# Kernel tuning notes

Hardware: AMD Instinct MI355X
Metric: run time of the kernel (lower is better)

The kernel has to match this reference:

```python
import jax
import jax.numpy as jnp
from jax import lax

D_MODEL = 2048
BATCH = 2
SEQ = 8192
DEPTH = 2

GRID_W = 64
CTX_LEN = 256
HEAD_DIM = 128
ROPE_BASE = 10000.0
EPS = 1e-6
Q_BLOCK = 128
NEG = -1e30

A_HEADS = 8
A_KV_HEADS = 2
B_HEADS = 8
B_Q_RANK = 512
B_KV_RANK = 512
B_NOPE = 128
B_ROPE = 64
B_V = 128
C_HEADS = 8
C_KV_HEADS = 2
C_WINDOW = 128
D_HEADS = 8
NA_KH = 8
NA_KW = 16

A_IN = (A_HEADS + 2 * A_KV_HEADS) * HEAD_DIM
B_IN = B_Q_RANK + B_KV_RANK + B_ROPE
AB_IN = A_IN + B_IN
AB_MIX = A_HEADS * HEAD_DIM + B_HEADS * B_V
C_IN = (C_HEADS + 2 * C_KV_HEADS) * HEAD_DIM
D_IN = 3 * D_HEADS * HEAD_DIM
CD_IN = C_IN + D_IN
CD_MIX = (C_HEADS + D_HEADS) * HEAD_DIM
D_FF = -(-8 * D_MODEL // (3 * 256)) * 256
N_AB = (DEPTH + 1) // 2
N_CD = DEPTH // 2


def rmsnorm(x, g):
    xf = x.astype(jnp.float32)
    xf = xf * lax.rsqrt(jnp.mean(xf * xf, axis=-1, keepdims=True) + EPS)
    return (xf * g.astype(jnp.float32)).astype(x.dtype)


def modulate(n, shift, scale):
    return n * (1 + scale) + shift


def swiglu(u, wg, wu, wd):
    return (jax.nn.silu(u @ wg) * (u @ wu)) @ wd


def rope_2d(n_tok, dim, dtype):
    t = jnp.arange(n_tok, dtype=jnp.int32)
    row = (t // GRID_W).astype(jnp.float32)
    col = (t % GRID_W).astype(jnp.float32)
    half = dim // 2
    inv_freq = ROPE_BASE ** (-jnp.arange(0, half, 2, dtype=jnp.float32) / half)
    ar = row[:, None] * inv_freq[None, :]
    ac = col[:, None] * inv_freq[None, :]
    ang = jnp.concatenate([ar, ar, ac, ac], axis=-1)
    return jnp.cos(ang).astype(dtype), jnp.sin(ang).astype(dtype)


def apply_rope(x, cos, sin):
    x1, x2, x3, x4 = jnp.split(x, 4, axis=-1)
    rot = jnp.concatenate([-x2, x1, -x4, x3], axis=-1)
    return x * cos[:, None, :] + rot * sin[:, None, :]


def softmax_attend(q, k, v, scale):
    s = jnp.einsum('bqgrd,bkgd->bgrqk', q, k, preferred_element_type=jnp.float32) * scale
    p = jax.nn.softmax(s, axis=-1).astype(v.dtype)
    return jnp.einsum('bgrqk,bkgd->bqgrd', p, v)


def dense_blocked(q, k, v, scale):
    B, L = q.shape[:2]
    nb = L // Q_BLOCK
    qb = jnp.moveaxis(q.reshape((B, nb, Q_BLOCK) + q.shape[2:]), 1, 0)
    ob = lax.map(lambda qi: softmax_attend(qi, k, v, scale), qb)
    return jnp.moveaxis(ob, 0, 1).reshape((B, L) + ob.shape[3:])


def qkv_heads(p, n_q, n_kv, qn, kn):
    B, L = p.shape[:2]
    q, k, v = jnp.split(p, [n_q * HEAD_DIM, (n_q + n_kv) * HEAD_DIM], axis=-1)
    q = rmsnorm(q.reshape(B, L, n_q, HEAD_DIM), qn)
    k = rmsnorm(k.reshape(B, L, n_kv, HEAD_DIM), kn)
    return q, k, v.reshape(B, L, n_kv, HEAD_DIM)


def mixer_a(p_lat, p_ctx, qn, kn, cos, sin, need_ctx):
    B, L = p_lat.shape[:2]
    n_ctx = p_ctx.shape[1]
    R = A_HEADS // A_KV_HEADS
    scale = HEAD_DIM ** -0.5
    qc, kc, vc = qkv_heads(p_ctx, A_HEADS, A_KV_HEADS, qn, kn)
    ql, kl, vl = qkv_heads(p_lat, A_HEADS, A_KV_HEADS, qn, kn)
    ql = apply_rope(ql, cos, sin)
    kl = apply_rope(kl, cos, sin)
    k_all = jnp.concatenate([kc, kl], axis=1)
    v_all = jnp.concatenate([vc, vl], axis=1)
    o_lat = dense_blocked(ql.reshape(B, L, A_KV_HEADS, R, HEAD_DIM), k_all, v_all, scale).reshape(B, L, A_HEADS * HEAD_DIM)
    o_ctx = None
    if need_ctx:
        o_ctx = softmax_attend(qc.reshape(B, n_ctx, A_KV_HEADS, R, HEAD_DIM), kc, vc, scale).reshape(B, n_ctx, A_HEADS * HEAD_DIM)
    return o_lat, o_ctx


def mla_heads(p, qa_n, kva_n, w_uq, w_ukv, rope):
    B, L = p.shape[:2]
    cq, ckv, kr = jnp.split(p, [B_Q_RANK, B_Q_RANK + B_KV_RANK], axis=-1)
    q = (rmsnorm(cq, qa_n) @ w_uq).reshape(B, L, B_HEADS, B_NOPE + B_ROPE)
    kv = (rmsnorm(ckv, kva_n) @ w_ukv).reshape(B, L, B_HEADS, B_NOPE + B_V)
    q_nope, q_rope = jnp.split(q, [B_NOPE], axis=-1)
    k_nope, v = jnp.split(kv, [B_NOPE], axis=-1)
    kr = kr[:, :, None, :]
    if rope is not None:
        q_rope = apply_rope(q_rope, rope[0], rope[1])
        kr = apply_rope(kr, rope[0], rope[1])
    q = jnp.concatenate([q_nope, q_rope], axis=-1)[:, :, :, None, :]
    k = jnp.concatenate([k_nope, jnp.broadcast_to(kr, (B, L, B_HEADS, B_ROPE))], axis=-1)
    return q, k, v


def mixer_b(p_lat, p_ctx, qa_n, kva_n, w_uq, w_ukv, cos, sin, need_ctx):
    B, L = p_lat.shape[:2]
    n_ctx = p_ctx.shape[1]
    scale = (B_NOPE + B_ROPE) ** -0.5
    qc, kc, vc = mla_heads(p_ctx, qa_n, kva_n, w_uq, w_ukv, None)
    ql, kl, vl = mla_heads(p_lat, qa_n, kva_n, w_uq, w_ukv, (cos, sin))
    k_all = jnp.concatenate([kc, kl], axis=1)
    v_all = jnp.concatenate([vc, vl], axis=1)
    o_lat = dense_blocked(ql, k_all, v_all, scale).reshape(B, L, B_HEADS * B_V)
    o_ctx = None
    if need_ctx:
        o_ctx = softmax_attend(qc, kc, vc, scale).reshape(B, n_ctx, B_HEADS * B_V)
    return o_lat, o_ctx


def mixer_c(p_lat, p_ctx, qn, kn, sink, cos, sin, need_ctx):
    B, L = p_lat.shape[:2]
    n_ctx = p_ctx.shape[1]
    G, R = C_KV_HEADS, C_HEADS // C_KV_HEADS
    nb = L // Q_BLOCK
    scale = HEAD_DIM ** -0.5
    sink_gr = sink.reshape(G, R).astype(jnp.float32)
    qc, kc, vc = qkv_heads(p_ctx, C_HEADS, C_KV_HEADS, qn, kn)
    ql, kl, vl = qkv_heads(p_lat, C_HEADS, C_KV_HEADS, qn, kn)
    ql = apply_rope(ql, cos, sin)
    kl = apply_rope(kl, cos, sin)
    qb = ql.reshape(B, nb, Q_BLOCK, G, R, HEAD_DIM)

    def band(t):
        tp = jnp.pad(t, ((0, 0), (Q_BLOCK, Q_BLOCK), (0, 0), (0, 0)))
        tb = tp.reshape(B, nb + 2, Q_BLOCK, G, HEAD_DIM)
        return jnp.concatenate([tb[:, :-2], tb[:, 1:-1], tb[:, 2:]], axis=2)

    kb, vb = band(kl), band(vl)
    n_idx = jnp.arange(nb)[:, None, None]
    qpos = n_idx * Q_BLOCK + jnp.arange(Q_BLOCK)[None, :, None]
    kpos = (n_idx - 1) * Q_BLOCK + jnp.arange(3 * Q_BLOCK)[None, None, :]
    valid = (jnp.abs(kpos - qpos) <= C_WINDOW) & (kpos >= 0) & (kpos < L)
    s_win = jnp.einsum('bnqgrd,bnkgd->bngrqk', qb, kb, preferred_element_type=jnp.float32) * scale
    s_win = jnp.where(valid[None, :, None, None], s_win, NEG)
    s_ctx = jnp.einsum('bnqgrd,bkgd->bngrqk', qb, kc, preferred_element_type=jnp.float32) * scale
    s_sink = jnp.broadcast_to(sink_gr[None, None, :, :, None, None], s_ctx.shape[:-1] + (1,))
    p = jax.nn.softmax(jnp.concatenate([s_ctx, s_win, s_sink], axis=-1), axis=-1).astype(vb.dtype)
    o = (jnp.einsum('bngrqk,bkgd->bnqgrd', p[..., :n_ctx], vc)
         + jnp.einsum('bngrqk,bnkgd->bnqgrd', p[..., n_ctx:n_ctx + 3 * Q_BLOCK], vb))
    o_lat = o.reshape(B, L, C_HEADS * HEAD_DIM)
    o_ctx = None
    if need_ctx:
        qcg = qc.reshape(B, n_ctx, G, R, HEAD_DIM)
        s = jnp.einsum('bqgrd,bkgd->bgrqk', qcg, kc, preferred_element_type=jnp.float32) * scale
        s_sink_c = jnp.broadcast_to(sink_gr[None, :, :, None, None], s.shape[:-1] + (1,))
        pc = jax.nn.softmax(jnp.concatenate([s, s_sink_c], axis=-1), axis=-1)[..., :n_ctx].astype(vc.dtype)
        o_ctx = jnp.einsum('bgrqk,bkgd->bqgrd', pc, vc).reshape(B, n_ctx, C_HEADS * HEAD_DIM)
    return o_lat, o_ctx


def mixer_d(p_lat, p_ctx, qn, kn, rpb, need_ctx):
    B, L = p_lat.shape[:2]
    n_ctx = p_ctx.shape[1]
    rows = L // GRID_W
    kh = min(NA_KH, rows)
    scale = HEAD_DIM ** -0.5
    qc, kc, vc = qkv_heads(p_ctx, D_HEADS, D_HEADS, qn, kn)
    ql, kl, vl = qkv_heads(p_lat, D_HEADS, D_HEADS, qn, kn)
    grid = (B, rows, GRID_W, D_HEADS, HEAD_DIM)
    qg, kg, vg = ql.reshape(grid), kl.reshape(grid), vl.reshape(grid)
    cols = jnp.arange(GRID_W)
    col_start = jnp.clip(cols - NA_KW // 2, 0, GRID_W - NA_KW)
    col_idx = col_start[:, None] + jnp.arange(NA_KW)[None, :]
    bias_cols = rpb[:, :, col_idx - cols[:, None] + NA_KW - 1].astype(jnp.float32)

    def row_block(args):
        qr, r = args
        rs = jnp.clip(r - kh // 2, 0, rows - kh)
        kq = lax.dynamic_slice_in_dim(kg, rs, kh, axis=1)[:, :, col_idx]
        vq = lax.dynamic_slice_in_dim(vg, rs, kh, axis=1)[:, :, col_idx]
        s_nb = jnp.einsum('bchd,bicjhd->bhcij', qr, kq, preferred_element_type=jnp.float32) * scale
        di = rs + jnp.arange(kh) - r
        s_nb = s_nb + jnp.transpose(bias_cols[:, di + NA_KH - 1], (0, 2, 1, 3))[None]
        s_ctx = jnp.einsum('bchd,bkhd->bhck', qr, kc, preferred_element_type=jnp.float32) * scale
        s = jnp.concatenate([s_ctx, s_nb.reshape(B, D_HEADS, GRID_W, kh * NA_KW)], axis=-1)
        p = jax.nn.softmax(s, axis=-1).astype(vq.dtype)
        p_nb = p[..., n_ctx:].reshape(B, D_HEADS, GRID_W, kh, NA_KW)
        return (jnp.einsum('bhck,bkhd->bchd', p[..., :n_ctx], vc)
                + jnp.einsum('bhcij,bicjhd->bchd', p_nb, vq))

    o = lax.map(row_block, (jnp.moveaxis(qg, 1, 0), jnp.arange(rows)))
    o_lat = jnp.moveaxis(o, 0, 1).reshape(B, L, D_HEADS * HEAD_DIM)
    o_ctx = None
    if need_ctx:
        o_ctx = softmax_attend(qc[:, :, :, None, :], kc, vc, scale).reshape(B, n_ctx, D_HEADS * HEAD_DIM)
    return o_lat, o_ctx


def setup_inputs(seed: int = 0) -> dict:
    key = jax.random.key(seed)
    ks = iter(jax.random.split(key, 32))
    f32 = jnp.float32

    def nrm(shape, s=1.0):
        return jax.random.normal(next(ks), shape, f32) * s

    def gain(shape):
        return 1.0 + nrm(shape, 0.02)

    D = D_MODEL
    return {
        'x': nrm((BATCH, SEQ, D)),
        'c': nrm((BATCH, D)),
        'ctx': nrm((BATCH, CTX_LEN, D)),
        'c_ctx': nrm((D,)),
        'w_mod': nrm((DEPTH, D, 6 * D), D ** -0.5),
        'b_mod': nrm((DEPTH, 6 * D), 0.02),
        'g_mix_pre': gain((DEPTH, D)),
        'g_mix_post': gain((DEPTH, D)),
        'g_ffn_pre': gain((DEPTH, D)),
# ... rest of the reference not shown
```

## Files before the change

### kernel.hip

```cpp
#include <hip/hip_runtime.h>
#include <hip/hip_cooperative_groups.h>
#include <cstdio>
#include <cstdint>
namespace cg = cooperative_groups;
__device__ __forceinline__ int fresh_tid(int wave0) { int l; asm volatile("v_mbcnt_lo_u32_b32 %0, -1, 0\n\tv_mbcnt_hi_u32_b32 %0, -1, %0" : "=v"(l)); return wave0 * 64 + l; }
namespace pg8 {
#define PG8_LAS __attribute__((address_space(3)))
typedef unsigned short bf16_t;
typedef short bf16x8 __attribute__((ext_vector_type(8)));
typedef float f32x4 __attribute__((ext_vector_type(4)));
typedef unsigned u32x4 __attribute__((ext_vector_type(4)));
constexpr int BM = 256, BK = 64, HALF = 128, HTB = HALF * BK * 2  , STAGE_BYTES = 8 * HTB, NXCD = 8, WGM = 8;

__host__ __device__ __forceinline__ int lds_byte(int r, int c) { const int st = (r >> 4) * 2 + (c >> 5), rr = r & 15, cc = c & 31, ob = rr * 64 + cc * 2; return st * 1024 + (ob ^ (((ob >> 9) & 1) << 5)); }
__host__ __device__ __forceinline__ void stage_rc(int b, int& R, int& C) { const int st = b / 1024, sb = b % 1024, swz = sb ^ (((sb >> 9) & 1) << 5); R = (st >> 1) * 16 + swz / 64; C = (st & 1) * 32 + (swz % 64) / 2; }
__host__ __device__ __forceinline__ int perm32(int rho) { const int n = rho >> 4, i = rho & 15; return 8 * (i >> 2) + 4 * n + (i & 3); }

struct Unit { int pm, pn; };
struct Gemm { const bf16_t* A; const bf16_t* Bt; int M, N, K, lda, ldb, nNr; };
__host__ __device__ __forceinline__ Gemm mk_gemm(const bf16_t* A, const bf16_t* Bt, int M, int N, int K, int lda) { Gemm g; g.A = A; g.Bt = Bt; g.M = M; g.N = N; g.K = K; g.lda = lda; g.ldb = K; g.nNr = N / BM; return g; }

struct StaticOrder {
    int nM, nN, nwg, G, c;
    __host__ __device__ void init(int M, int N, int G_, int c_) { nM = M / BM; nN = N / BM; nwg = nM * nN; G = G_; c = c_; }
// ... 196 lines not shown
}
}
namespace att {
typedef unsigned short bf16;
typedef short bf16x8 __attribute__((ext_vector_type(8)));
typedef short s16x4 __attribute__((ext_vector_type(4)));
typedef float f32x16 __attribute__((ext_vector_type(16)));
typedef unsigned u32x4 __attribute__((ext_vector_type(4)));
constexpr int NW = 8, QBLK = 32, KVBLK = 64;
constexpr int SHM_V = KVBLK * 128 * 2;
#define SBAR() __builtin_amdgcn_sched_barrier(0)
__device__ __forceinline__ int crow(int r, int hi) { return (r & 3) + 8 * (r >> 2) + 4 * hi; }
__device__ __forceinline__ unsigned cvtpk(float lo, float hi) { unsigned r; asm volatile("v_cvt_pk_bf16_f32 %0, %1, %2" : "=v"(r) : "v"(lo), "v"(hi)); return r; }

struct Args {
  const bf16* Q; const bf16* K; const bf16* K2; const bf16* V; bf16* O;
  int ldq, ldk, ldk2, ldv, ldo;
  int NT, nctx, ctx_row0, lat_row0;
  float C, thr_raw;
  int qpos0, kpos0;
  float sink_l2;
  int r0, klo;
  const float* rpb; float inv_scale;
};

__device__ __forceinline__ void partialSM(f32x16& p0, f32x16& p1, float& m_reg, float& mn, float& alpha, const float C, const float thr_raw) {
  float pmax = p0[0];
#pragma unroll
  for (int r = 1; r < 16; ++r) pmax = fmaxf(pmax, p0[r]);
#pragma unroll
  for (int r = 0; r < 16; ++r) pmax = fmaxf(pmax, p1[r]);
  { auto rr = __builtin_amdgcn_permlane32_swap(__float_as_uint(pmax), __float_as_uint(pmax), false, false);
    pmax = fmaxf(__uint_as_float(rr[0]), __uint_as_float(rr[1])); }
  if (__builtin_expect(__all(pmax - m_reg <= thr_raw), 1)) { mn = m_reg; alpha = 1.f; }
  else { mn = fmaxf(m_reg, pmax); alpha = __builtin_amdgcn_exp2f((m_reg - mn) * C); m_reg = mn; }
  const float mnC = -mn * C;
#pragma unroll
  for (int r = 0; r < 16; ++r) p0[r] = fmaf(p0[r], C, mnC);
#pragma unroll
  for (int r = 0; r < 16; ++r) p1[r] = fmaf(p1[r], C, mnC);
#pragma unroll
  for (int r = 0; r < 16; ++r) p0[r] = __builtin_amdgcn_exp2f(p0[r]);
}
__device__ __forceinline__ void finishSM(f32x16& p0, f32x16& p1, float alpha, float& l_reg, bf16x8& pa0, bf16x8& pa1, bf16x8& pa2, bf16x8& pa3) {
#pragma unroll
  for (int r = 0; r < 16; ++r) p1[r] = __builtin_amdgcn_exp2f(p1[r]);
  float ps = 0;
#pragma unroll
  for (int r = 0; r < 16; ++r) ps += p0[r];
#pragma unroll
  for (int r = 0; r < 16; ++r) ps += p1[r];
  { auto rr = __builtin_amdgcn_permlane32_swap(__float_as_uint(ps), __float_as_uint(ps), false, false);
    ps = __uint_as_float(rr[0]) + __uint_as_float(rr[1]); }
  l_reg = l_reg * alpha + ps;
#define PK4(P, BASE, OUT) do { unsigned a0 = cvtpk(P[BASE + 0], P[BASE + 1]), a1 = cvtpk(P[BASE + 2], P[BASE + 3]);   \
    unsigned b0 = cvtpk(P[BASE + 4], P[BASE + 5]), b1 = cvtpk(P[BASE + 6], P[BASE + 7]);                              \
    auto r0 = __builtin_amdgcn_permlane32_swap(a0, b0, false, false); auto r1 = __builtin_amdgcn_permlane32_swap(a1, b1, false, false); \
    u32x4 w = {r0[0], r1[0], r0[1], r1[1]}; OUT = *reinterpret_cast<bf16x8*>(&w); } while (0)
  PK4(p0, 0, pa0); PK4(p0, 8, pa1); PK4(p1, 0, pa2); PK4(p1, 8, pa3);
#undef PK4
}
template <int DQ> __device__ __forceinline__ int kswz(int row, int colB) { return row * (DQ * 2) + (colB ^ ((row & 7) << 4)); }
template <int DQ> __device__ __forceinline__ void qkt(f32x16& p0, f32x16& p1, const char* Ks, const bf16x8* qr, int r32, int hi) {
  p0 = f32x16{}; p1 = f32x16{};
#pragma unroll
  for (int d0 = 0; d0 < DQ / 16; ++d0) { const int cb = (d0 * 16 + hi * 8) * 2;
    const bf16x8 b0 = *reinterpret_cast<const bf16x8*>(Ks + kswz<DQ>(r32, cb));
    const bf16x8 b1 = *reinterpret_cast<const bf16x8*>(Ks + kswz<DQ>(32 + r32, cb));
    p0 = __builtin_amdgcn_mfma_f32_32x32x16_bf16(b0, qr[d0], p0, 0, 0, 0);
    p1 = __builtin_amdgcn_mfma_f32_32x32x16_bf16(b1, qr[d0], p1, 0, 0, 0); }
}
__device__ __forceinline__ int v_st(int k, int c) { const int kk = (k & ~0xC) | ((k & 4) << 1) | ((k & 8) >> 1); return ((kk >> 3) * 4 + (c >> 5)) * 512 + ((kk & 7) * 32 + (c & 31)) * 2; }
__device__ __forceinline__ int v_rd_base(int lane) { return ((lane & 3) << 3) | (((lane >> 2) & 3) << 6) | (((lane >> 4) & 1) << 5) | (((lane >> 5) & 1) << 8); }
constexpr int v_rd_off(int d0, int ks, int half) { return d0 * 512 + ks * 4096 + half * 2048; }
template <int OFF> __device__ __forceinline__ s16x4 tr_read(int vb) {
  s16x4 r; asm volatile("ds_read_b64_tr_b16 %0, %1 offset:%2" : "=&v"(r) : "v"(vb), "i"(OFF) : "memory"); return r;
}
template <int D0> __device__ __forceinline__ void pv_one(f32x16& od, int vb, bf16x8 pa0, bf16x8 pa1, bf16x8 pa2, bf16x8 pa3) {
  const s16x4 l0 = tr_read<v_rd_off(D0, 0, 0)>(vb), h0 = tr_read<v_rd_off(D0, 0, 1)>(vb), l1 = tr_read<v_rd_off(D0, 1, 0)>(vb), h1 = tr_read<v_rd_off(D0, 1, 1)>(vb);
  const s16x4 l2 = tr_read<v_rd_off(D0, 2, 0)>(vb), h2 = tr_read<v_rd_off(D0, 2, 1)>(vb), l3 = tr_read<v_rd_off(D0, 3, 0)>(vb), h3 = tr_read<v_rd_off(D0, 3, 1)>(vb);
  asm volatile("s_waitcnt lgkmcnt(0)" ::: "memory"); SBAR();
#define PK(L, H) (bf16x8){L[0], L[1], L[2], L[3], H[0], H[1], H[2], H[3]}
  od = __builtin_amdgcn_mfma_f32_32x32x16_bf16(pa0, PK(l0, h0), od, 0, 0, 0);
  od = __builtin_amdgcn_mfma_f32_32x32x16_bf16(pa1, PK(l1, h1), od, 0, 0, 0);
  od = __builtin_amdgcn_mfma_f32_32x32x16_bf16(pa2, PK(l2, h2), od, 0, 0, 0);
  od = __builtin_amdgcn_mfma_f32_32x32x16_bf16(pa3, PK(l3, h3), od, 0, 0, 0);
#undef PK
}
__device__ __forceinline__ void pv_d0(f32x16* o, int vb, bf16x8 pa0, bf16x8 pa1, bf16x8 pa2, bf16x8 pa3) {
  pv_one<0>(o[0], vb, pa0, pa1, pa2, pa3); pv_one<1>(o[1], vb, pa0, pa1, pa2, pa3); pv_one<2>(o[2], vb, pa0, pa1, pa2, pa3); pv_one<3>(o[3], vb, pa0, pa1, pa2, pa3);
}
// ... 12 lines not shown
    } else {
      const int kr = a.klo + (t - a.nctx), rq = a.r0 + (wid >> 1);
      const int rs = min(max(rq - 4, 0), 120);
      if (kr < rs || kr >= rs + 8) {
#pragma unroll
        for (int r = 0; r < 16; ++r) { p0[r] = -1e30f; p1[r] = -1e30f; }
        return; }
      const int c = (wid & 1) * 32 + r32, cs = min(max(c - 8, 0), 48);
      int cb = 4 * hi - c + 63, vb = 4 * hi - cs;
      asm volatile("" : "+v"(cb), "+v"(vb));
      const float* bp = bias_lds + (kr - rq + 7) * 128 + cb;
#pragma unroll
      for (int r = 0; r < 16; ++r) { const int k0 = (r & 3) + 8 * (r >> 2), k1 = k0 + 32;
        const float b0 = bp[k0], b1 = bp[k1];
        p0[r] = ((unsigned)(k0 + vb) < 16u) ? fmaf(b0, a.inv_scale, p0[r]) : -1e30f;
        p1[r] = ((unsigned)(k1 + vb) < 16u) ? fmaf(b1, a.inv_scale, p1[r]) : -1e30f;
        if ((r & 3) == 3) SBAR(); }
    }
  }
}

template <int DQ, int MODE>
__device__ __forceinline__ void attn_unit(const Args& a, char* lds, const int wave0) {
  constexpr int SHM_K = KVBLK * DQ * 2, NQ = DQ / 16, SDEPTH = (DQ == 192 || MODE == 2) ? 1 : 2;
  const int tid = fresh_tid(wave0), wid = tid >> 6, lane = tid & 63, r32 = lane & 31, hi = lane >> 5;
  char* V_lds = lds; char* K_lds = lds + 2 * SHM_V;
  float* ws = (float*)(lds + 2 * SHM_V + 2 * SHM_K) + wid * 64; float* li_l = ws; float* al_l = ws + 32;
  float* bias_l = (float*)(lds + 2 * SHM_V + 2 * SHM_K + 2048);
  if constexpr (MODE == 2) { if (tid < 465) bias_l[(tid / 31) * 128 + 48 + (tid % 31)] = a.rpb[tid]; }
  float m_reg = -1e30f, l_reg = 0; f32x16 o[4] = {}; bf16x8 qr[NQ];
  const float C = a.C, thr_raw = a.thr_raw;
  const bf16* Qw = a.Q + (long)(wid * QBLK + r32) * a.ldq + hi * 8;
#pragma unroll
  for (int d0 = 0; d0 < NQ; ++d0) qr[d0] = *reinterpret_cast<const bf16x8*>(Qw + d0 * 16);
  const int sr = tid >> 4, sc = (tid & 15) * 8, vst0 = v_st(sr, sc), vst1 = v_st(32 + sr, sc);
  const int sr2 = tid >> 3, sc2 = (tid & 7) * 8;
  const int vb0 = (int)(uintptr_t)V_lds + v_rd_base(lane);
  struct { bf16x8 vs0, vs1, ks0, ks1, ks2; } sr_[SDEPTH];
  const int vo0 = sr * a.ldv + sc, vo1 = (32 + sr) * a.ldv + sc, ko0 = sr * a.ldk + sc, ko1 = (32 + sr) * a.ldk + sc, ko2 = sr2 * a.ldk2 + sc2;
#define KROW(t) ((t) < a.nctx ? a.ctx_row0 + 64 * (t) : a.lat_row0 + 64 * ((t) - a.nctx))
#define SLOAD(i, t) do { const long kr_ = KROW(t); const bf16* vp_ = a.V + kr_ * a.ldv; const bf16* kp_ = a.K + kr_ * a.ldk; \
    sr_[i].vs0 = *reinterpret_cast<const bf16x8*>(vp_ + vo0); sr_[i].vs1 = *reinterpret_cast<const bf16x8*>(vp_ + vo1); \
    sr_[i].ks0 = *reinterpret_cast<const bf16x8*>(kp_ + ko0); sr_[i].ks1 = *reinterpret_cast<const bf16x8*>(kp_ + ko1); \
    if constexpr (DQ == 192) sr_[i].ks2 = *reinterpret_cast<const bf16x8*>(a.K2 + kr_ * a.ldk2 + ko2); } while (0)
#define SWRITE(b, i) do { *(bf16x8*)(V_lds + (b) * SHM_V + vst0) = sr_[i].vs0; *(bf16x8*)(V_lds + (b) * SHM_V + vst1) = sr_[i].vs1; \
    *(bf16x8*)(K_lds + (b) * SHM_K + kswz<DQ>(sr, sc * 2)) = sr_[i].ks0; *(bf16x8*)(K_lds + (b) * SHM_K + kswz<DQ>(32 + sr, sc * 2)) = sr_[i].ks1; \
    if constexpr (DQ == 192) *(bf16x8*)(K_lds + (b) * SHM_K + kswz<DQ>(sr2, 256 + sc2 * 2)) = sr_[i].ks2; } while (0)
#define SWAIT() do { if constexpr (SDEPTH == 1) asm volatile("s_waitcnt vmcnt(0)" ::: "memory"); else asm volatile("s_waitcnt vmcnt(4)" ::: "memory"); } while (0)
#define RESC(al) do { if (__any((al) < 1.f)) { if (hi == 0) al_l[r32] = (al); asm volatile("s_waitcnt lgkmcnt(0)" ::: "memory"); \
    _Pragma("unroll") for (int d = 0; d < 4; ++d) _Pragma("unroll") for (int r = 0; r < 16; ++r) o[d][r] *= al_l[crow(r, hi)]; } } while (0)
  f32x16 pA0, pA1, pB0, pB1; float mnA, mnB, alA, alB; bf16x8 pa0, pa1, pa2, pa3; const int NT = a.NT;
  constexpr int SE = 0, SO = SDEPTH - 1;
  SLOAD(SE, 0); asm volatile("s_waitcnt vmcnt(0)" ::: "memory"); SWRITE(0, SE); __syncthreads();
  qkt<DQ>(pA0, pA1, K_lds, qr, r32, hi); maskf<MODE>(pA0, pA1, 0, a, wid, r32, hi, bias_l); partialSM(pA0, pA1, m_reg, mnA, alA, C, thr_raw);
  SLOAD(SO, 1); if constexpr (SDEPTH == 2) { if (2 < NT) SLOAD(SE, 2); }
  SWAIT(); SWRITE(1, SO); __syncthreads();
  for (int j = 1; j + 1 < NT; j += 2) {
    SBAR(); qkt<DQ>(pB0, pB1, K_lds + SHM_K, qr, r32, hi); maskf<MODE>(pB0, pB1, j, a, wid, r32, hi, bias_l);
    finishSM(pA0, pA1, alA, l_reg, pa0, pa1, pa2, pa3); SBAR();
    SLOAD(SO, j + SDEPTH); SBAR();
    pv_d0(o, vb0, pa0, pa1, pa2, pa3); partialSM(pB0, pB1, m_reg, mnB, alB, C, thr_raw);
    __syncthreads(); SWAIT(); SWRITE(0, SE);
    RESC(alB); __syncthreads();
    SBAR(); qkt<DQ>(pA0, pA1, K_lds, qr, r32, hi); maskf<MODE>(pA0, pA1, j + 1, a, wid, r32, hi, bias_l);
    finishSM(pB0, pB1, alB, l_reg, pa0, pa1, pa2, pa3); SBAR();
    if (SDEPTH == 1 || j + 3 < NT) SLOAD(SE, j + 1 + SDEPTH); SBAR();
    pv_d0(o, vb0 + SHM_V, pa0, pa1, pa2, pa3); partialSM(pA0, pA1, m_reg, mnA, alA, C, thr_raw);
    __syncthreads(); SWAIT(); SWRITE(1, SO);
    RESC(alA); __syncthreads();
  }
  SBAR(); qkt<DQ>(pB0, pB1, K_lds + SHM_K, qr, r32, hi); maskf<MODE>(pB0, pB1, NT - 1, a, wid, r32, hi, bias_l);
  finishSM(pA0, pA1, alA, l_reg, pa0, pa1, pa2, pa3); SBAR();
  pv_d0(o, vb0, pa0, pa1, pa2, pa3); partialSM(pB0, pB1, m_reg, mnB, alB, C, thr_raw);
  __syncthreads(); RESC(alB);
  finishSM(pB0, pB1, alB, l_reg, pa0, pa1, pa2, pa3); SBAR();
  pv_d0(o, vb0 + SHM_V, pa0, pa1, pa2, pa3);
  if constexpr (MODE == 1) l_reg += __builtin_amdgcn_exp2f(a.sink_l2 - m_reg * C);
  if (hi == 0) li_l[r32] = l_reg; asm volatile("s_waitcnt lgkmcnt(0)" ::: "memory");
  float rli[16];
#pragma unroll
  for (int r = 0; r < 16; ++r) rli[r] = __builtin_amdgcn_rcpf(li_l[crow(r, hi)]);
  bf16* Ow = a.O + (long)(wid * QBLK) * a.ldo;
#pragma unroll
  for (int r = 0; r < 16; ++r) { const int orow = crow(r, hi);
#pragma unroll
    for (int d0 = 0; d0 < 4; ++d0) { const float v = o[d0][r] * rli[r]; unsigned u = __float_as_uint(v); u = (u + 0x7fffu + ((u >> 16) & 1u)) >> 16; Ow[(long)orow * a.ldo + d0 * 32 + r32] = (bf16)u; } }
  __syncthreads();
#undef KROW
#undef SLOAD
#undef SWRITE
#undef SWAIT
#undef RESC
}
#undef SBAR
}
#define LAS __attribute__((address_space(3)))
typedef unsigned short bf16;
typedef float f32x4 __attribute__((ext_vector_type(4)));
typedef unsigned v4u __attribute__((ext_vector_type(4)));
typedef unsigned v2u __attribute__((ext_vector_type(2)));
constexpr int NWAVES = 8, NTHR = 512;
constexpr int DM = 2048, SEQ = 8192, NCTX = 256, MLAT = 2 * SEQ, MALL = MLAT + 2 * NCTX, DFF = 5632;
constexpr int N_IN0 = 2816, N_IN1 = 4608, N_UQ = 1536, N_UKV = 2048, N_GU = 2 * DFF;
constexpr float EPS = 1e-6f;
constexpr size_t MiB = 1u << 20;
constexpr size_t WS_MOD = 0, WS_BAR = 512 * 1024, BAR_BYTES = 16384;
constexpr size_t WS_WIN0 = 1 * MiB, WS_WUQ = WS_WIN0 + 11 * MiB, WS_WUKV = WS_WUQ + 2 * MiB, WS_WOUT0 = WS_WUKV + 2 * MiB, WS_WIN1 = WS_WOUT0 + 8 * MiB, WS_WOUT1 = WS_WIN1 + 18 * MiB,
                 WS_WGU = WS_WOUT1 + 8 * MiB, WS_WD = WS_WGU + 88 * MiB, WS_HCTX = WS_WD + 44 * MiB;
constexpr size_t WS_UO = WS_HCTX + 4 * MiB;
constexpr size_t WS_OB = WS_UO + 66 * MiB;
constexpr size_t WS_BIG = WS_UO + 132 * MiB;
constexpr size_t WS_QB = WS_BIG + 91 * MiB, WS_KVB = WS_BIG + 141 * MiB, WS_UB = WS_BIG + 149 * MiB, WS_END = WS_BIG + 215 * MiB;
static_assert((size_t)MALL * DM * 2 == 66 * MiB && (size_t)MALL * N_IN0 * 2 <= 91 * MiB && (size_t)MALL * N_UQ * 2 <= 50 * MiB && (size_t)MALL * N_IN1 * 2 <= 149 * MiB && (size_t)MALL * DFF * 2 <= 215 * MiB, "ws map");

__device__ __forceinline__ unsigned f2bf(float f) { unsigned u = __builtin_bit_cast(unsigned, f); return (u + 0x7fffu + ((u >> 16) & 1u)) >> 16; }
// ... 128 lines not shown
    __syncthreads();
    const int c4 = tid % 24, ks = tid / 24;
    if (ks < 21) {
        const float* W = a->in[4] + (size_t)layer * 2048 * 12288 + col0 + 4 * c4;
        f32x4 a0 = {0, 0, 0, 0}, a1 = a0, a2 = a0;
#pragma unroll 4
        for (int k = ks; k < 2048; k += 21) { const f32x4 w = *(const f32x4*)(W + (size_t)k * 12288); a0 += w * sv[k]; a1 += w * sv[2048 + k]; a2 += w * sv[4096 + k]; }
        LAS float* r = red + ks * 288 + 4 * c4;
        *(LAS f32x4*)(r) = a0; *(LAS f32x4*)(r + 96) = a1; *(LAS f32x4*)(r + 192) = a2;
    }
    __syncthreads();
    if (tid < 288) { float s = 0.f;
        for (int q = 0; q < 21; ++q) s += red[q * 288 + tid];
        const int v = tid / 96, j = tid % 96;
        ((float*)(a->ws + WS_MOD))[(size_t)(layer * 3 + v) * 12288 + col0 + j] = s + a->in[5][layer * 12288 + col0 + j]; }
    __syncthreads();
}
__device__ __forceinline__ void store_u(bf16* urow, int lane, const f32x4 (&v)[8], float rstd, const float* g, const float* sh, const float* sc) {
#pragma unroll
    for (int j = 0; j < 8; ++j) { const int ci = 256 * j + 4 * lane; const f32x4 g4 = *(const f32x4*)(g + ci), s4 = *(const f32x4*)(sc + ci), h4 = *(const f32x4*)(sh + ci);
        const f32x4 t = (v[j] * rstd * g4) * (1.0f + s4) + h4; v2u w; w.x = pk2(t[0], t[1]); w.y = pk2(t[2], t[3]); *(v2u*)(urow + ci) = w; }
}
__device__ __forceinline__ void pass_pre(const float* hlat, const float* hctx, const float* g, const float* mod, int sh_off, int sc_off, bf16* U, int nrows, int gw, int NGW, int lane) {
    for (int m = gw; m < nrows; m += NGW) {
        const float* src = m < MLAT ? hlat + (size_t)m * DM : hctx + (size_t)(m - MLAT) * DM; const float* mv = mod + (m < MLAT ? (m >> 13) : 2) * 12288;
        f32x4 v[8]; float ss = 0.f;
#pragma unroll
        for (int j = 0; j < 8; ++j) { v[j] = *(const f32x4*)(src + 256 * j + 4 * lane); ss += (v[j][0] * v[j][0] + v[j][1] * v[j][1]) + (v[j][2] * v[j][2] + v[j][3] * v[j][3]); }
        const float rstd = rsqrtf(wave_sum(ss, lane) * (1.0f / DM) + EPS);
        store_u(U + (size_t)m * DM, lane, v, rstd, g, mv + sh_off, mv + sc_off);
    }
}
__device__ __forceinline__ void pass_post(const bf16* o16, const float* opart, const float* hlat, const float* hctx, float* olat, float* octx, const float* gpost, const float* mod, int gt_off,
                                          const float* gpre, const float* modu, int sh_off, int sc_off, bf16* U, int nrows, int gw, int NGW, int lane) {
    for (int m0 = gw; m0 < nrows; m0 += 2 * NGW) {
        int mr[2]; mr[0] = m0; mr[1] = m0 + NGW; const bool two = mr[1] < nrows; if (!two) mr[1] = m0;
        f32x4 v[2][8], hh[2][8]; float ss[2];
#pragma unroll
        for (int r = 0; r < 2; ++r) { const int m = mr[r]; ss[r] = 0.f;
            const float* hs = m < MLAT ? hlat + (size_t)m * DM : hctx + (size_t)(m - MLAT) * DM;
            if (m < MLAT) { const bf16* orow = o16 + (size_t)m * DM;
#pragma unroll
                for (int j = 0; j < 8; ++j) { const v2u raw = *(const v2u*)(orow + 256 * j + 4 * lane);
                    v[r][j] = (f32x4){__uint_as_float(raw.x << 16), __uint_as_float(raw.x & 0xffff0000u), __uint_as_float(raw.y << 16), __uint_as_float(raw.y & 0xffff0000u)}; }
            } else { const float* orow = opart + (size_t)(m - MLAT) * DM;
#pragma unroll
                for (int j = 0; j < 8; ++j) { const int ci = 256 * j + 4 * lane;
                    v[r][j] = (*(const f32x4*)(orow + ci) + *(const f32x4*)(orow + ci + (size_t)512 * DM)) + (*(const f32x4*)(orow + ci + (size_t)1024 * DM) + *(const f32x4*)(orow + ci + (size_t)1536 * DM)); } }
#pragma unroll
            for (int j = 0; j < 8; ++j) hh[r][j] = *(const f32x4*)(hs + 256 * j + 4 * lane);
        }
#pragma unroll
        for (int r = 0; r < 2; ++r)
// ... 69 lines not shown
__device__ __forceinline__ void prep_cd(bf16* P, const float* cqn, const float* ckn, const float* dqn, const float* dkn, int gw, int NGW, int lane) {
    const int ia = 64 * (lane >> 5) + (lane & 31);
    for (int m = gw; m < MALL; m += NGW) {
        bf16* row = P + (size_t)m * N_IN1; const bool lat = m < MLAT; const int t = m & (SEQ - 1); const float pr = (float)(t >> 6), pc = (float)(t & 63);
        float cs = 1.f, sn = 0.f; if (lat) rope_cs((lane >> 5) ? pc : pr, lane & 31, 1.0f / 32.0f, cs, sn);
        float xk[2], yk[2], xd[8], yd[8];
        heads_load<2>(row + 1024, ia, xk, yk); heads_load<8>(row + 2560, ia, xd, yd);
        if (lat) {
            float xq[8], yq[8], xe[8], ye[8];
            heads_load<8>(row, ia, xq, yq); heads_load<8>(row + 1536, ia, xe, ye);
            heads_finish<8>(row, ia, xq, yq, cqn, true, cs, sn, lane); heads_finish<8>(row + 1536, ia, xe, ye, dqn, false, 1.f, 0.f, lane);
        }
        heads_finish<2>(row + 1024, ia, xk, yk, ckn, lat, cs, sn, lane); heads_finish<8>(row + 2560, ia, xd, yd, dkn, false, 1.f, 0.f, lane);
    }
}
constexpr float LOG2E = 1.4426950408889634f;
__device__ __forceinline__ void attn_phase_ab(const bf16* P0, const bf16* QB, const bf16* KVB, bf16* OB, char* lds, const int wave0) {
    const int c = blockIdx.x, G = gridDim.x;
    for (int id = c; id < 1024 + 32; id += G) {
        att::Args a{};
        int mixer, b, h, qrow0, NT;
        if (id < 1024) { const int rnd = id >> 8, cc = id & 255; mixer = rnd >> 1; b = rnd & 1; h = cc & 7; qrow0 = b * SEQ + (cc >> 3) * 256; NT = 132; }
        else { const int cc = id - 1024; mixer = cc >> 4; b = (cc >> 3) & 1; h = cc & 7; qrow0 = MLAT + b * NCTX; NT = 4; }
        a.NT = NT; a.nctx = 4; a.ctx_row0 = MLAT + b * NCTX; a.lat_row0 = b * SEQ; a.ldo = DM;
        if (mixer == 0) {
            a.Q = P0 + (size_t)qrow0 * N_IN0 + h * 128; a.ldq = N_IN0; a.K = P0 + 1024 + (h >> 2) * 128; a.ldk = N_IN0; a.K2 = nullptr; a.ldk2 = 0; a.V = P0 + 1280 + (h >> 2) * 128; a.ldv = N_IN0;
            a.O = OB + (size_t)qrow0 * DM + h * 128; const float scale = 0.08838834764831845f; a.C = scale * LOG2E; a.thr_raw = 8.0f / scale;

#ifndef DIS_A
            att::attn_unit<128, 0>(a, lds, wave0);
#endif

        } else {
            a.Q = QB + (size_t)qrow0 * N_UQ + h * 192; a.ldq = N_UQ; a.K = KVB + h * 256; a.ldk = N_UKV; a.K2 = P0 + 2560; a.ldk2 = N_IN0; a.V = KVB + h * 256 + 128; a.ldv = N_UKV;
            a.O = OB + (size_t)qrow0 * DM + 1024 + h * 128; const float scale = 0.07216878364870322f; a.C = scale * LOG2E; a.thr_raw = 8.0f / scale;

#ifndef DIS_B
            att::attn_unit<192, 0>(a, lds, wave0);
#endif

        }
    }
}
__device__ __forceinline__ void attn_phase_cd(const bf16* P1, bf16* OB, const float* sink, const float* rpb, char* lds, const int wave0) {
    const int c = blockIdx.x, G = gridDim.x;
    for (int id = c; id < 1024; id += G) {
        att::Args a{};
// ... 66 lines not shown
    for (int rep_ = 0; rep_ < PROBE_S; ++rep_) {
    { PHASE_IDS(); p0_mod(kargs(), ldsl, tid); }
    { PHASE_IDS(); p0_weights(kargs(), ldsl, gw, NGW, wave, lane); }
    }
    GSYNC();
    { PHASE_IDS(); pass_pre(x_, ctx_, kargs()->in[6], MOD_, 0, DM, UA_, MALL, gw, NGW, lane); }
    GSYNC();
    for (int L = 0; L < 2; ++L) {

        const int Mrows = L == 0 ? MALL : MLAT;
        { pg8::Gemm g = pg8::mk_gemm(L == 0 ? UA_ : UB_, (const bf16*)(WSB + (L == 0 ? WS_WIN0 : WS_WIN1)), MALL, L == 0 ? N_IN0 : N_IN1, DM, DM);
          pg8::StaticOrder S; S.init(g.M, g.N, G, (int)blockIdx.x); pg8::EpiBf16 E{PB_, g.N};
          for (int rep_ = 0; rep_ < PROBE_G; ++rep_) pg8::gemm_phase<pg8::EpiBf16, pg8::StaticOrder, true, true>(ldsl, g, S, E, wave0); }
        GSYNC();
        if (L == 0) {
            { PHASE_IDS(); prep_ab(PB_, kargs()->in[15], kargs()->in[16], kargs()->in[17], kargs()->in[18], gw, NGW, lane); }
            GSYNC();
            for (int q = 0; q < 2; ++q) {
                pg8::Gemm g = pg8::mk_gemm(PB_ + (q == 0 ? 1536 : 2048), (const bf16*)(WSB + (q == 0 ? WS_WUQ : WS_WUKV)), MALL, q == 0 ? N_UQ : N_UKV, 512, N_IN0);
                pg8::StaticOrder S; S.init(g.M, g.N, G, (int)blockIdx.x); pg8::EpiBf16 E{q == 0 ? QB_ : KVB_, g.N};
                for (int rep_ = 0; rep_ < PROBE_G; ++rep_) pg8::gemm_phase<pg8::EpiBf16, pg8::StaticOrder, true, true>(ldsl, g, S, E, wave0);
            }
            GSYNC();
            { PHASE_IDS(); prep_qb(QB_, gw, NGW, lane); }
            GSYNC();
            for (int rep_ = 0; rep_ < PROBE_A; ++rep_) attn_phase_ab(PB_, QB_, KVB_, OB_, (char*)lds, wave0);
        } else {
            { PHASE_IDS(); prep_cd(PB_, kargs()->in[23], kargs()->in[24], kargs()->in[26], kargs()->in[27], gw, NGW, lane); }
            GSYNC();
            for (int rep_ = 0; rep_ < PROBE_A; ++rep_) attn_phase_cd(PB_, OB_, kargs()->in[25], kargs()->in[28], (char*)lds, wave0);
        }
        GSYNC();
        { pg8::Gemm g = pg8::mk_gemm(OB_, (const bf16*)(WSB + (L == 0 ? WS_WOUT0 : WS_WOUT1)), MLAT, DM, DM, DM);
          pg8::StaticOrder S; S.init(g.M, g.N, G, (int)blockIdx.x); pg8::EpiBf16 E{OFB_, DM};
          for (int rep_ = 0; rep_ < PROBE_G; ++rep_) pg8::gemm_phase<pg8::EpiBf16, pg8::StaticOrder, true, true>(ldsl, g, S, E, wave0); }
        if (L == 0) { pg8::Gemm g = pg8::mk_gemm(OB_ + (size_t)MLAT * DM, (const bf16*)(WSB + WS_WOUT0), 2 * NCTX, 4 * DM, DM / 4, DM); g.ldb = DM; g.nNr = DM / 256;
          pg8::StaticOrder S; S.init(g.M, g.N, G, (int)blockIdx.x); pg8::EpiF32Split E{OFP_, DM, DM / 256, (size_t)2 * NCTX * DM};
          for (int rep_ = 0; rep_ < PROBE_G; ++rep_) pg8::gemm_phase<pg8::EpiF32Split, pg8::StaticOrder, true, true>(ldsl, g, S, E, wave0); }
        GSYNC();
        { PHASE_IDS(); pass_post(OFB_, OFP_, L == 0 ? x_ : out_, L == 0 ? ctx_ : hctx_, out_, hctx_, kargs()->in[7] + L * DM, MOD_ + (size_t)L * 3 * 12288, 2 * DM, kargs()->in[8] + L * DM, MOD_ + (size_t)L * 3 * 12288, 3 * DM, 4 * DM, UA_, Mrows, gw, NGW, lane); }
        GSYNC();
        { pg8::Gemm g = pg8::mk_gemm(UA_, (const bf16*)(WSB + WS_WGU + (size_t)L * 44 * MiB), Mrows, N_GU, DM, DM);
          pg8::StaticOrder S; S.init(g.M, g.N, G, (int)blockIdx.x); pg8::EpiSwiglu E{ACT_, DFF};
          for (int rep_ = 0; rep_ < PROBE_G; ++rep_) pg8::gemm_phase<pg8::EpiSwiglu, pg8::StaticOrder, true, true>(ldsl, g, S, E, wave0); }
        GSYNC();
        { pg8::Gemm g = pg8::mk_gemm(ACT_, (const bf16*)(WSB + WS_WD + (size_t)L * 22 * MiB), MLAT, DM, DFF, DFF);
          pg8::StaticOrder S; S.init(g.M, g.N, G, (int)blockIdx.x); pg8::EpiBf16 E{FB_, DM};
          for (int rep_ = 0; rep_ < PROBE_G; ++rep_) pg8::gemm_phase<pg8::EpiBf16, pg8::StaticOrder, true, true>(ldsl, g, S, E, wave0); }
// ... 33 lines not shown
```

Measured before the change: 4.850 ms.

## Restructure attention pipeline, fuse MLA query rope, and batch pre-norm rows

The attention loop is rebuilt around a single-register staging set with a triple-buffered V and double-buffered K in LDS, one barrier per step, and precomputed swizzled K addresses that use LDS address-space pointers. The separate prep_qb pass and its grid sync are removed: the 2-D rotary on the MLA query rope part is now computed in registers inside the attention unit for latent queries. The pre-norm pass handles two rows per wave iteration to raise memory-level parallelism. These changes cut a grid-wide phase and its sync and reduce barrier stalls. In exchange they add extra LDS footprint and redundant per-head trig math, and hand-rounded bf16 rotary that may differ slightly from the old prep pass.

```diff
diff --git a/kernel.hip b/kernel.hip
--- a/kernel.hip
+++ b/kernel.hip
@@ -242,6 +242,7 @@
   float sink_l2;
   int r0, klo;
   const float* rpb; float inv_scale;
+  int qrope_t0;
 };
 
 __device__ __forceinline__ void partialSM(f32x16& p0, f32x16& p1, float& m_reg, float& mn, float& alpha, const float C, const float thr_raw) {
@@ -281,12 +282,14 @@
 #undef PK4
 }
 template <int DQ> __device__ __forceinline__ int kswz(int row, int colB) { return row * (DQ * 2) + (colB ^ ((row & 7) << 4)); }
-template <int DQ> __device__ __forceinline__ void qkt(f32x16& p0, f32x16& p1, const char* Ks, const bf16x8* qr, int r32, int hi) {
+typedef const __attribute__((address_space(3))) bf16x8* lds_b128_ptr;
+template <int DQ> __device__ __forceinline__ void qkt(f32x16& p0, f32x16& p1, const int (&kx)[4], int koff, const bf16x8* qr) {
   p0 = f32x16{}; p1 = f32x16{};
-#pragma unroll
-  for (int d0 = 0; d0 < DQ / 16; ++d0) { const int cb = (d0 * 16 + hi * 8) * 2;
-    const bf16x8 b0 = *reinterpret_cast<const bf16x8*>(Ks + kswz<DQ>(r32, cb));
-    const bf16x8 b1 = *reinterpret_cast<const bf16x8*>(Ks + kswz<DQ>(32 + r32, cb));
+  lds_b128_ptr k0 = (lds_b128_ptr)(unsigned)(kx[0] + koff), k1 = (lds_b128_ptr)(unsigned)(kx[1] + koff), k2 = (lds_b128_ptr)(unsigned)(kx[2] + koff), k3 = (lds_b128_ptr)(unsigned)(kx[3] + koff);
+#pragma unroll
+  for (int d0 = 0; d0 < DQ / 16; ++d0) { lds_b128_ptr kp = (d0 & 3) == 0 ? k0 : (d0 & 3) == 1 ? k1 : (d0 & 3) == 2 ? k2 : k3;
+    const bf16x8 b0 = kp[(d0 >> 2) * 8];
+    const bf16x8 b1 = kp[(d0 >> 2) * 8 + 32 * DQ * 2 / 16];
     p0 = __builtin_amdgcn_mfma_f32_32x32x16_bf16(b0, qr[d0], p0, 0, 0, 0);
     p1 = __builtin_amdgcn_mfma_f32_32x32x16_bf16(b1, qr[d0], p1, 0, 0, 0); }
 }
@@ -345,59 +348,67 @@
 
 template <int DQ, int MODE>
 __device__ __forceinline__ void attn_unit(const Args& a, char* lds, const int wave0) {
-  constexpr int SHM_K = KVBLK * DQ * 2, NQ = DQ / 16, SDEPTH = (DQ == 192 || MODE == 2) ? 1 : 2;
+  constexpr int SHM_K = KVBLK * DQ * 2, NQ = DQ / 16, OFF_K = 3 * SHM_V, OFF_WS = OFF_K + 2 * SHM_K;
   const int tid = fresh_tid(wave0), wid = tid >> 6, lane = tid & 63, r32 = lane & 31, hi = lane >> 5;
-  char* V_lds = lds; char* K_lds = lds + 2 * SHM_V;
-  float* ws = (float*)(lds + 2 * SHM_V + 2 * SHM_K) + wid * 64; float* li_l = ws; float* al_l = ws + 32;
-  float* bias_l = (float*)(lds + 2 * SHM_V + 2 * SHM_K + 2048);
+  char* V_lds = lds; char* K_lds = lds + OFF_K;
+  float* ws = (float*)(lds + OFF_WS) + wid * 64; float* li_l = ws; float* al_l = ws + 32;
+  float* bias_l = (float*)(lds + OFF_WS + 2048);
   if constexpr (MODE == 2) { if (tid < 465) bias_l[(tid / 31) * 128 + 48 + (tid % 31)] = a.rpb[tid]; }
   float m_reg = -1e30f, l_reg = 0; f32x16 o[4] = {}; bf16x8 qr[NQ];
   const float C = a.C, thr_raw = a.thr_raw;
   const bf16* Qw = a.Q + (long)(wid * QBLK + r32) * a.ldq + hi * 8;
 #pragma unroll
   for (int d0 = 0; d0 < NQ; ++d0) qr[d0] = *reinterpret_cast<const bf16x8*>(Qw + d0 * 16);
+  if constexpr (DQ == 192) {
+    if (a.qrope_t0 >= 0) { const int t = a.qrope_t0 + wid * QBLK + r32; const float prow = (float)(t >> 6), pcol = (float)(t & 63);
+#pragma unroll
+      for (int half = 0; half < 2; ++half) { bf16x8 xa = qr[8 + 2 * half], xb = qr[9 + 2 * half]; const float pos = half ? pcol : prow;
+#pragma unroll
+        for (int e = 0; e < 8; ++e) { const int j = hi * 8 + e;
+          const float inv_freq = __builtin_amdgcn_exp2f(-(float)j * (13.287712379549449f / 16.0f)); float rev = pos * inv_freq * 0.15915494309189535f; rev -= rintf(rev);
+          const float sn = __builtin_amdgcn_sinf(rev), cs = __builtin_amdgcn_cosf(rev);
+          const float x = __uint_as_float(((unsigned)(unsigned short)xa[e]) << 16), y = __uint_as_float(((unsigned)(unsigned short)xb[e]) << 16);
+          const float nx = x * cs - y * sn, ny = y * cs + x * sn; unsigned ux = __float_as_uint(nx), uy = __float_as_uint(ny);
+          ux = (ux + 0x7fffu + ((ux >> 16) & 1u)) >> 16; uy = (uy + 0x7fffu + ((uy >> 16) & 1u)) >> 16; xa[e] = (short)ux; xb[e] = (short)uy; }
+        qr[8 + 2 * half] = xa; qr[9 + 2 * half] = xb; } } }
   const int sr = tid >> 4, sc = (tid & 15) * 8, vst0 = v_st(sr, sc), vst1 = v_st(32 + sr, sc);
   const int sr2 = tid >> 3, sc2 = (tid & 7) * 8;
   const int vb0 = (int)(uintptr_t)V_lds + v_rd_base(lane);
-  struct { bf16x8 vs0, vs1, ks0, ks1, ks2; } sr_[SDEPTH];
+  int kx[4];
+#pragma unroll
+  for (int q = 0; q < 4; ++q) kx[q] = (int)(uintptr_t)K_lds + r32 * (DQ * 2) + ((q * 32 + hi * 16) ^ ((r32 & 7) << 4));
+  bf16x8 s_vs0, s_vs1, s_ks0, s_ks1, s_ks2;
   const int vo0 = sr * a.ldv + sc, vo1 = (32 + sr) * a.ldv + sc, ko0 = sr * a.ldk + sc, ko1 = (32 + sr) * a.ldk + sc, ko2 = sr2 * a.ldk2 + sc2;
 #define KROW(t) ((t) < a.nctx ? a.ctx_row0 + 64 * (t) : a.lat_row0 + 64 * ((t) - a.nctx))
-#define SLOAD(i, t) do { const long kr_ = KROW(t); const bf16* vp_ = a.V + kr_ * a.ldv; const bf16* kp_ = a.K + kr_ * a.ldk; \
-    sr_[i].vs0 = *reinterpret_cast<const bf16x8*>(vp_ + vo0); sr_[i].vs1 = *reinterpret_cast<const bf16x8*>(vp_ + vo1); \
-    sr_[i].ks0 = *reinterpret_cast<const bf16x8*>(kp_ + ko0); sr_[i].ks1 = *reinterpret_cast<const bf16x8*>(kp_ + ko1); \
-    if constexpr (DQ == 192) sr_[i].ks2 = *reinterpret_cast<const bf16x8*>(a.K2 + kr_ * a.ldk2 + ko2); } while (0)
-#define SWRITE(b, i) do { *(bf16x8*)(V_lds + (b) * SHM_V + vst0) = sr_[i].vs0; *(bf16x8*)(V_lds + (b) * SHM_V + vst1) = sr_[i].vs1; \
-    *(bf16x8*)(K_lds + (b) * SHM_K + kswz<DQ>(sr, sc * 2)) = sr_[i].ks0; *(bf16x8*)(K_lds + (b) * SHM_K + kswz<DQ>(32 + sr, sc * 2)) = sr_[i].ks1; \
-    if constexpr (DQ == 192) *(bf16x8*)(K_lds + (b) * SHM_K + kswz<DQ>(sr2, 256 + sc2 * 2)) = sr_[i].ks2; } while (0)
-#define SWAIT() do { if constexpr (SDEPTH == 1) asm volatile("s_waitcnt vmcnt(0)" ::: "memory"); else asm volatile("s_waitcnt vmcnt(4)" ::: "memory"); } while (0)
+#define SLOAD(t) do { const long kr_ = KROW(t); const bf16* vp_ = a.V + kr_ * a.ldv; const bf16* kp_ = a.K + kr_ * a.ldk; \
+    s_vs0 = *reinterpret_cast<const bf16x8*>(vp_ + vo0); s_vs1 = *reinterpret_cast<const bf16x8*>(vp_ + vo1); \
+    s_ks0 = *reinterpret_cast<const bf16x8*>(kp_ + ko0); s_ks1 = *reinterpret_cast<const bf16x8*>(kp_ + ko1); \
+    if constexpr (DQ == 192) s_ks2 = *reinterpret_cast<const bf16x8*>(a.K2 + kr_ * a.ldk2 + ko2); } while (0)
+#define SWRITE(t) do { char* vd_ = V_lds + ((t) % 3) * SHM_V; char* kd_ = K_lds + ((t) & 1) * SHM_K; \
+    *(bf16x8*)(vd_ + vst0) = s_vs0; *(bf16x8*)(vd_ + vst1) = s_vs1; \
+    *(bf16x8*)(kd_ + kswz<DQ>(sr, sc * 2)) = s_ks0; *(bf16x8*)(kd_ + kswz<DQ>(32 + sr, sc * 2)) = s_ks1; \
+    if constexpr (DQ == 192) *(bf16x8*)(kd_ + kswz<DQ>(sr2, 256 + sc2 * 2)) = s_ks2; } while (0)
 #define RESC(al) do { if (__any((al) < 1.f)) { if (hi == 0) al_l[r32] = (al); asm volatile("s_waitcnt lgkmcnt(0)" ::: "memory"); \
     _Pragma("unroll") for (int d = 0; d < 4; ++d) _Pragma("unroll") for (int r = 0; r < 16; ++r) o[d][r] *= al_l[crow(r, hi)]; } } while (0)
   f32x16 pA0, pA1, pB0, pB1; float mnA, mnB, alA, alB; bf16x8 pa0, pa1, pa2, pa3; const int NT = a.NT;
-  constexpr int SE = 0, SO = SDEPTH - 1;
-  SLOAD(SE, 0); asm volatile("s_waitcnt vmcnt(0)" ::: "memory"); SWRITE(0, SE); __syncthreads();
-  qkt<DQ>(pA0, pA1, K_lds, qr, r32, hi); maskf<MODE>(pA0, pA1, 0, a, wid, r32, hi, bias_l); partialSM(pA0, pA1, m_reg, mnA, alA, C, thr_raw);
-  SLOAD(SO, 1); if constexpr (SDEPTH == 2) { if (2 < NT) SLOAD(SE, 2); }
-  SWAIT(); SWRITE(1, SO); __syncthreads();
+#define STEP(j, PN0, PN1, MNN, ALN, PP0, PP1, ALP) do { const int j_ = (j); \
+    __syncthreads(); \
+    if (j_ + 1 < NT) SWRITE(j_ + 1); \
+    SBAR(); qkt<DQ>(PN0, PN1, kx, (j_ & 1) * SHM_K, qr); maskf<MODE>(PN0, PN1, j_, a, wid, r32, hi, bias_l); \
+    finishSM(PP0, PP1, ALP, l_reg, pa0, pa1, pa2, pa3); SBAR(); \
+    if (j_ + 2 < NT) SLOAD(j_ + 2); SBAR(); \
+    pv_d0(o, vb0 + ((j_ - 1) % 3) * SHM_V, pa0, pa1, pa2, pa3); partialSM(PN0, PN1, m_reg, MNN, ALN, C, thr_raw); \
+    RESC(ALN); } while (0)
+  SLOAD(0); SWRITE(0); SLOAD(1); SWRITE(1); if (2 < NT) SLOAD(2);
+  __syncthreads();
+  qkt<DQ>(pA0, pA1, kx, 0, qr); maskf<MODE>(pA0, pA1, 0, a, wid, r32, hi, bias_l); partialSM(pA0, pA1, m_reg, mnA, alA, C, thr_raw);
   for (int j = 1; j + 1 < NT; j += 2) {
-    SBAR(); qkt<DQ>(pB0, pB1, K_lds + SHM_K, qr, r32, hi); maskf<MODE>(pB0, pB1, j, a, wid, r32, hi, bias_l);
-    finishSM(pA0, pA1, alA, l_reg, pa0, pa1, pa2, pa3); SBAR();
-    SLOAD(SO, j + SDEPTH); SBAR();
-    pv_d0(o, vb0, pa0, pa1, pa2, pa3); partialSM(pB0, pB1, m_reg, mnB, alB, C, thr_raw);
-    __syncthreads(); SWAIT(); SWRITE(0, SE);
-    RESC(alB); __syncthreads();
-    SBAR(); qkt<DQ>(pA0, pA1, K_lds, qr, r32, hi); maskf<MODE>(pA0, pA1, j + 1, a, wid, r32, hi, bias_l);
-    finishSM(pB0, pB1, alB, l_reg, pa0, pa1, pa2, pa3); SBAR();
-    if (SDEPTH == 1 || j + 3 < NT) SLOAD(SE, j + 1 + SDEPTH); SBAR();
-    pv_d0(o, vb0 + SHM_V, pa0, pa1, pa2, pa3); partialSM(pA0, pA1, m_reg, mnA, alA, C, thr_raw);
-    __syncthreads(); SWAIT(); SWRITE(1, SO);
-    RESC(alA); __syncthreads();
+    STEP(j, pB0, pB1, mnB, alB, pA0, pA1, alA);
+    STEP(j + 1, pA0, pA1, mnA, alA, pB0, pB1, alB);
   }
-  SBAR(); qkt<DQ>(pB0, pB1, K_lds + SHM_K, qr, r32, hi); maskf<MODE>(pB0, pB1, NT - 1, a, wid, r32, hi, bias_l);
-  finishSM(pA0, pA1, alA, l_reg, pa0, pa1, pa2, pa3); SBAR();
-  pv_d0(o, vb0, pa0, pa1, pa2, pa3); partialSM(pB0, pB1, m_reg, mnB, alB, C, thr_raw);
-  __syncthreads(); RESC(alB);
+  STEP(NT - 1, pB0, pB1, mnB, alB, pA0, pA1, alA);
   finishSM(pB0, pB1, alB, l_reg, pa0, pa1, pa2, pa3); SBAR();
-  pv_d0(o, vb0 + SHM_V, pa0, pa1, pa2, pa3);
+  pv_d0(o, vb0 + ((NT - 1) % 3) * SHM_V, pa0, pa1, pa2, pa3);
   if constexpr (MODE == 1) l_reg += __builtin_amdgcn_exp2f(a.sink_l2 - m_reg * C);
   if (hi == 0) li_l[r32] = l_reg; asm volatile("s_waitcnt lgkmcnt(0)" ::: "memory");
   float rli[16];
@@ -412,8 +423,8 @@
 #undef KROW
 #undef SLOAD
 #undef SWRITE
-#undef SWAIT
 #undef RESC
+#undef STEP
 }
 #undef SBAR
 }
@@ -588,13 +599,21 @@
         const f32x4 t = (v[j] * rstd * g4) * (1.0f + s4) + h4; v2u w; w.x = pk2(t[0], t[1]); w.y = pk2(t[2], t[3]); *(v2u*)(urow + ci) = w; }
 }
 __device__ __forceinline__ void pass_pre(const float* hlat, const float* hctx, const float* g, const float* mod, int sh_off, int sc_off, bf16* U, int nrows, int gw, int NGW, int lane) {
-    for (int m = gw; m < nrows; m += NGW) {
-        const float* src = m < MLAT ? hlat + (size_t)m * DM : hctx + (size_t)(m - MLAT) * DM; const float* mv = mod + (m < MLAT ? (m >> 13) : 2) * 12288;
-        f32x4 v[8]; float ss = 0.f;
-#pragma unroll
-        for (int j = 0; j < 8; ++j) { v[j] = *(const f32x4*)(src + 256 * j + 4 * lane); ss += (v[j][0] * v[j][0] + v[j][1] * v[j][1]) + (v[j][2] * v[j][2] + v[j][3] * v[j][3]); }
-        const float rstd = rsqrtf(wave_sum(ss, lane) * (1.0f / DM) + EPS);
-        store_u(U + (size_t)m * DM, lane, v, rstd, g, mv + sh_off, mv + sc_off);
+    for (int m0 = gw; m0 < nrows; m0 += 2 * NGW) {
+        int mr[2]; mr[0] = m0; mr[1] = m0 + NGW; const bool two = mr[1] < nrows; if (!two) mr[1] = m0;
+        f32x4 v[2][8]; float ss[2];
+#pragma unroll
+        for (int r = 0; r < 2; ++r) { const int m = mr[r]; const float* src = m < MLAT ? hlat + (size_t)m * DM : hctx + (size_t)(m - MLAT) * DM;
+#pragma unroll
+            for (int j = 0; j < 8; ++j) v[r][j] = *(const f32x4*)(src + 256 * j + 4 * lane); }
+#pragma unroll
+        for (int r = 0; r < 2; ++r) { ss[r] = 0.f;
+#pragma unroll
+            for (int j = 0; j < 8; ++j) ss[r] += (v[r][j][0] * v[r][j][0] + v[r][j][1] * v[r][j][1]) + (v[r][j][2] * v[r][j][2] + v[r][j][3] * v[r][j][3]); }
+#pragma unroll
+        for (int r = 0; r < 2; ++r) { if (r == 1 && !two) break; const int m = mr[r]; const float* mv = mod + (m < MLAT ? (m >> 13) : 2) * 12288;
+            const float rstd = rsqrtf(wave_sum(ss[r], lane) * (1.0f / DM) + EPS);
+            store_u(U + (size_t)m * DM, lane, v[r], rstd, g, mv + sh_off, mv + sc_off); }
     }
 }
 __device__ __forceinline__ void pass_post(const bf16* o16, const float* opart, const float* hlat, const float* hctx, float* olat, float* octx, const float* gpost, const float* mod, int gt_off,
@@ -710,7 +729,7 @@
         int mixer, b, h, qrow0, NT;
         if (id < 1024) { const int rnd = id >> 8, cc = id & 255; mixer = rnd >> 1; b = rnd & 1; h = cc & 7; qrow0 = b * SEQ + (cc >> 3) * 256; NT = 132; }
         else { const int cc = id - 1024; mixer = cc >> 4; b = (cc >> 3) & 1; h = cc & 7; qrow0 = MLAT + b * NCTX; NT = 4; }
-        a.NT = NT; a.nctx = 4; a.ctx_row0 = MLAT + b * NCTX; a.lat_row0 = b * SEQ; a.ldo = DM;
+        a.NT = NT; a.nctx = 4; a.ctx_row0 = MLAT + b * NCTX; a.lat_row0 = b * SEQ; a.ldo = DM; a.qrope_t0 = (id < 1024) ? (qrow0 - b * SEQ) : -1;
         if (mixer == 0) {
             a.Q = P0 + (size_t)qrow0 * N_IN0 + h * 128; a.ldq = N_IN0; a.K = P0 + 1024 + (h >> 2) * 128; a.ldk = N_IN0; a.K2 = nullptr; a.ldk2 = 0; a.V = P0 + 1280 + (h >> 2) * 128; a.ldv = N_IN0;
             a.O = OB + (size_t)qrow0 * DM + h * 128; const float scale = 0.08838834764831845f; a.C = scale * LOG2E; a.thr_raw = 8.0f / scale;
@@ -823,8 +842,6 @@
                 for (int rep_ = 0; rep_ < PROBE_G; ++rep_) pg8::gemm_phase<pg8::EpiBf16, pg8::StaticOrder, true, true>(ldsl, g, S, E, wave0);
             }
             GSYNC();
-            { PHASE_IDS(); prep_qb(QB_, gw, NGW, lane); }
-            GSYNC();
             for (int rep_ = 0; rep_ < PROBE_A; ++rep_) attn_phase_ab(PB_, QB_, KVB_, OB_, (char*)lds, wave0);
         } else {
             { PHASE_IDS(); prep_cd(PB_, kargs()->in[23], kargs()->in[24], kargs()->in[26], kargs()->in[27], gw, NGW, lane); }
```

Result: no change. 4.813 ms (-0.8%).
